# Performance work log

Measured on AMD Instinct MI355X. Metric: run time of the kernel, lower is better.

The kernel has to match this reference:

```python
"""Two layers of a hybrid chunk-causal streaming encoder, one inference step for two request groups.

Layer: x += 0.5*SwiGLU1(RMSNorm(x)); x += W_out[concat(diffattn | multiscale pool | short gated conv)](RMSNorm(x)) with one combined
input projection W_in; x += 0.5*SwiGLU2(RMSNorm(x)). Final RMSNorm.

Inputs:
  x_prompt (BATCH, SEQ, D_MODEL), positions 0..SEQ-1, no history
  x_sample (DEC_BATCH, DEC_SEQ, D_MODEL), positions PAST_LEN..PAST_LEN+DEC_SEQ-1
  cache_k, cache_v (DEPTH, DEC_BATCH, PAST_LEN, A_HEADS, 2*A_HEAD_DIM): rotated keys [k1|k2] and values
  state_pool (DEPTH, DEC_BATCH, POOL_HIST, B_WIDTH): last 15 pooling-mixer input rows
  state_conv (DEPTH, DEC_BATCH, CONV_W-1, C_WIDTH): last 2 gated conv input rows
Returns (y_prompt, y_sample, k_prompt, v_prompt, pool_prompt, conv_prompt, k_sample, v_sample, pool_sample, conv_sample):
  y_prompt (BATCH, SEQ, D_MODEL); y_sample (DEC_BATCH, DEC_SEQ, D_MODEL)
  k_prompt, v_prompt (DEPTH, BATCH, SEQ, A_HEADS, 2*A_HEAD_DIM)
  pool_prompt (DEPTH, BATCH, POOL_HIST, B_WIDTH); conv_prompt (DEPTH, BATCH, CONV_W-1, C_WIDTH)
  k_sample, v_sample (DEPTH, DEC_BATCH, DEC_SEQ, A_HEADS, 2*A_HEAD_DIM)
  pool_sample (DEPTH, DEC_BATCH, POOL_HIST, B_WIDTH); conv_sample (DEPTH, DEC_BATCH, CONV_W-1, C_WIDTH)
"""
import math
import jax, jax.numpy as jnp
from jax import lax


D_MODEL = 1024
BATCH = 8
SEQ = 2048
DEPTH = 2
DEC_BATCH = 8
DEC_SEQ = 32
PAST_LEN = 4096

CHUNK = 64
QBLK = 128
D_MIX = D_MODEL
A_WIDTH = D_MIX // 2
A_HEAD_DIM = 64
A_HEADS = A_WIDTH // (2 * A_HEAD_DIM)
A_VDIM = 2 * A_HEAD_DIM
ATTN_SCALE = A_HEAD_DIM ** -0.5
B_WIDTH = D_MIX // 4
POOL_WINDOWS = (2, 4, 8, 16)
N_POOL_GROUPS = len(POOL_WINDOWS)
POOL_GROUP = B_WIDTH // N_POOL_GROUPS
POOL_HIST = max(POOL_WINDOWS) - 1
C_WIDTH = D_MIX // 4
CONV_W = 3
D_FF = 2816
ROPE_THETA = 10000.0
EPS = 1e-6
NEG_INF = -1e30
D_IN = 3 * A_WIDTH + B_WIDTH + 3 * C_WIDTH
SPLITS = [A_WIDTH, 2 * A_WIDTH, 3 * A_WIDTH, 3 * A_WIDTH + B_WIDTH,
          3 * A_WIDTH + B_WIDTH + C_WIDTH, 3 * A_WIDTH + B_WIDTH + 2 * C_WIDTH]


F32 = jnp.float32


def rmsnorm(x, g):
    xf = x.astype(F32)
    y = xf * lax.rsqrt(jnp.mean(xf * xf, axis=-1, keepdims=True) + EPS)
    return (y * g.astype(F32)).astype(x.dtype)


def swiglu(x, wg, wu, wd):
    return (jax.nn.silu(x @ wg) * (x @ wu)) @ wd


def rope(x, pos):
    half = A_HEAD_DIM // 2
    inv = jnp.power(ROPE_THETA, -jnp.arange(half, dtype=F32) / half)
    ang = pos.astype(F32)[:, None] * inv[None, :]
    cos = jnp.cos(ang)[None, :, None, None, :]
    sin = jnp.sin(ang)[None, :, None, None, :]
    xf = x.astype(F32)
    x1, x2 = xf[..., :half], xf[..., half:]
    return jnp.concatenate([x1 * cos - x2 * sin, x2 * cos + x1 * sin], axis=-1).astype(x.dtype)


def diff_attend(q, k, v, mask, lam):
    s = jnp.einsum('bqhcd,bkhcd->bhcqk', q.astype(F32), k) * ATTN_SCALE
    if mask is not None:
        s = jnp.where(mask, s, NEG_INF)
    p = jax.nn.softmax(s, axis=-1)
    a = p[:, :, 0] - lam * p[:, :, 1]
    return jnp.einsum('bhqk,bkhe->bqhe', a, v)


def pool_mix(u_ext, pos, w_pool, scale):
    bsz, tot, _ = u_ext.shape
    t = tot - POOL_HIST
    uf = u_ext.astype(F32)
    cs = jnp.concatenate([jnp.zeros((bsz, 1, B_WIDTH), F32), jnp.cumsum(uf, axis=1)], axis=1)
    cur = uf[:, POOL_HIST:]
    outs = []
    for gi, w in enumerate(POOL_WINDOWS):
        lo, hi = gi * POOL_GROUP, (gi + 1) * POOL_GROUP
        wsum = cs[:, POOL_HIST + 1:, lo:hi] - cs[:, POOL_HIST + 1 - w:POOL_HIST + 1 - w + t, lo:hi]
        cnt = jnp.minimum(pos + 1, w).astype(F32)[None, :, None]
        outs.append(wsum / cnt - cur[..., lo:hi])
    d = jnp.stack(outs, axis=2)
    y = jnp.einsum('btgc,gce->btge', d, w_pool.astype(F32)).reshape(bsz, t, B_WIDTH)
    return (y * scale.astype(F32)).astype(u_ext.dtype)


def short_conv(v_ext, w):
    t = v_ext.shape[1] - (CONV_W - 1)
    y = w[0] * v_ext[:, 0:t]
    for j in range(1, CONV_W):
        y = y + w[j] * v_ext[:, j:j + t]
    return y


def run_trunk(x, pos, cache_k, cache_v, state_pool, state_conv, p):
    bsz, t, _ = x.shape
    new_k, new_v, new_pool, new_conv = [], [], [], []
    for l in range(DEPTH):
        h = rmsnorm(x, p['norm_ffn1'][l])
        x = x + 0.5 * swiglu(h, p['ffn1_gate'][l], p['ffn1_up'][l], p['ffn1_down'][l])
        h = rmsnorm(x, p['norm_mix'][l])
        z = h @ p['w_in'][l]
        q, k, v, u, hc, bg, cg = jnp.split(z, SPLITS, axis=-1)
        q = rope(q.reshape(bsz, t, A_HEADS, 2, A_HEAD_DIM), pos)
        k = rope(k.reshape(bsz, t, A_HEADS, 2, A_HEAD_DIM), pos)
        v = v.reshape(bsz, t, A_HEADS, A_VDIM)
        lam_init = 0.8 - 0.6 * math.exp(-0.3 * l)
        lq1, lk1 = p['lambda_q1'][l].astype(F32), p['lambda_k1'][l].astype(F32)
        lq2, lk2 = p['lambda_q2'][l].astype(F32), p['lambda_k2'][l].astype(F32)
        lam = jnp.exp(jnp.sum(lq1 * lk1)) - jnp.exp(jnp.sum(lq2 * lk2)) + lam_init
        cv = cg * hc
        if cache_k is None:
            kf, vf = k.astype(F32), v.astype(F32)
            nblk = t // QBLK
            qb = q.reshape(bsz, nblk, QBLK, A_HEADS, 2, A_HEAD_DIM).swapaxes(0, 1)
            key_chunk = jnp.arange(t) // CHUNK

            def blk(args):
                qi, bi = args
                q_chunk = (bi * QBLK + jnp.arange(QBLK)) // CHUNK
                mask = key_chunk[None, :] <= q_chunk[:, None]
                return diff_attend(qi, kf, vf, mask, lam)

            o = lax.map(blk, (qb, jnp.arange(nblk)))
            o = o.swapaxes(0, 1).reshape(bsz, t, A_HEADS, A_VDIM)
            pool_ext = jnp.concatenate([jnp.zeros((bsz, POOL_HIST, B_WIDTH), u.dtype), u], axis=1)
            conv_ext = jnp.concatenate([jnp.zeros((bsz, CONV_W - 1, C_WIDTH), cv.dtype), cv], axis=1)
        else:
            past = cache_k.shape[2]
            ck = cache_k[l].reshape(bsz, past, A_HEADS, 2, A_HEAD_DIM)
            k_all = jnp.concatenate([ck.astype(F32), k.astype(F32)], axis=1)
            v_all = jnp.concatenate([cache_v[l].astype(F32), v.astype(F32)], axis=1)
            o = diff_attend(q, k_all, v_all, None, lam)
            pool_ext = jnp.concatenate([state_pool[l].astype(u.dtype), u], axis=1)
            conv_ext = jnp.concatenate([state_conv[l].astype(cv.dtype), cv], axis=1)
        o = rmsnorm(o, p['subln'][l]) * (1.0 - lam_init)
        y_attn = o.reshape(bsz, t, A_WIDTH).astype(x.dtype)
        y_pool = pool_mix(pool_ext, pos, p['pool_w'][l], p['pool_scale'][l])
        y_conv = bg * short_conv(conv_ext, p['conv_w'][l])
        mix = jnp.concatenate([y_attn, y_pool, y_conv], axis=-1) @ p['w_out'][l]
        x = x + mix
        h = rmsnorm(x, p['norm_ffn2'][l])
        x = x + 0.5 * swiglu(h, p['ffn2_gate'][l], p['ffn2_up'][l], p['ffn2_down'][l])
        new_k.append(k.reshape(bsz, t, A_HEADS, 2 * A_HEAD_DIM))
        new_v.append(v)
        new_pool.append(pool_ext[:, -POOL_HIST:])
        new_conv.append(conv_ext[:, -(CONV_W - 1):])
    x = rmsnorm(x, p['final_norm'])
    return x, jnp.stack(new_k), jnp.stack(new_v), jnp.stack(new_pool), jnp.stack(new_conv)


def setup_inputs(seed: int = 0) -> dict:
    key = jax.random.key(seed)
    ks = jax.random.split(key, 32)

    def nrm(k, shape, s):
        return jax.random.normal(k, shape, F32) * s

    def gain(k, shape):
        return 1.0 + 0.1 * jax.random.normal(k, shape, F32)

    return {
        'x_prompt': nrm(ks[0], (BATCH, SEQ, D_MODEL), 1.0),
        'x_sample': nrm(ks[1], (DEC_BATCH, DEC_SEQ, D_MODEL), 1.0),
        'cache_k': nrm(ks[2], (DEPTH, DEC_BATCH, PAST_LEN, A_HEADS, 2 * A_HEAD_DIM), 1.0),
        'cache_v': nrm(ks[3], (DEPTH, DEC_BATCH, PAST_LEN, A_HEADS, A_VDIM), 1.0),
        'state_pool': nrm(ks[4], (DEPTH, DEC_BATCH, POOL_HIST, B_WIDTH), 1.0),
        'state_conv': nrm(ks[5], (DEPTH, DEC_BATCH, CONV_W - 1, C_WIDTH), 1.0),
        'norm_ffn1': gain(ks[6], (DEPTH, D_MODEL)),
        'ffn1_gate': nrm(ks[7], (DEPTH, D_MODEL, D_FF), D_MODEL ** -0.5),
        'ffn1_up': nrm(ks[8], (DEPTH, D_MODEL, D_FF), D_MODEL ** -0.5),
        'ffn1_down': nrm(ks[9], (DEPTH, D_FF, D_MODEL), D_FF ** -0.5),
        'norm_mix': gain(ks[10], (DEPTH, D_MODEL)),
        'w_in': nrm(ks[11], (DEPTH, D_MODEL, D_IN), D_MODEL ** -0.5),
        'lambda_q1': nrm(ks[12], (DEPTH, A_HEAD_DIM), 0.1),
        'lambda_k1': nrm(ks[13], (DEPTH, A_HEAD_DIM), 0.1),
        'lambda_q2': nrm(ks[14], (DEPTH, A_HEAD_DIM), 0.1),
        'lambda_k2': nrm(ks[15], (DEPTH, A_HEAD_DIM), 0.1),
        'subln': gain(ks[16], (DEPTH, A_VDIM)),
        'pool_w': nrm(ks[17], (DEPTH, N_POOL_GROUPS, POOL_GROUP, POOL_GROUP), POOL_GROUP ** -0.5),
        'pool_scale': gain(ks[18], (DEPTH, B_WIDTH)),
        'conv_w': nrm(ks[19], (DEPTH, CONV_W, C_WIDTH), CONV_W ** -0.5),
        'w_out': nrm(ks[20], (DEPTH, D_MIX, D_MODEL), D_MIX ** -0.5),
        'norm_ffn2': gain(ks[21], (DEPTH, D_MODEL)),
        'ffn2_gate': nrm(ks[22], (DEPTH, D_MODEL, D_FF), D_MODEL ** -0.5),
        'ffn2_up': nrm(ks[23], (DEPTH, D_MODEL, D_FF), D_MODEL ** -0.5),
        'ffn2_down': nrm(ks[24], (DEPTH, D_FF, D_MODEL), D_FF ** -0.5),
        'final_norm': gain(ks[25], (D_MODEL,)),
    }


def reference(x_prompt, x_sample, cache_k, cache_v, state_pool, state_conv,
              norm_ffn1, ffn1_gate, ffn1_up, ffn1_down, norm_mix, w_in,
              lambda_q1, lambda_k1, lambda_q2, lambda_k2, subln, pool_w, pool_scale, conv_w,
              w_out, norm_ffn2, ffn2_gate, ffn2_up, ffn2_down, final_norm):
    p = {
        'norm_ffn1': norm_ffn1, 'ffn1_gate': ffn1_gate, 'ffn1_up': ffn1_up, 'ffn1_down': ffn1_down,
        'norm_mix': norm_mix, 'w_in': w_in,
        'lambda_q1': lambda_q1, 'lambda_k1': lambda_k1, 'lambda_q2': lambda_q2, 'lambda_k2': lambda_k2,
        'subln': subln, 'pool_w': pool_w, 'pool_scale': pool_scale, 'conv_w': conv_w, 'w_out': w_out,
        'norm_ffn2': norm_ffn2, 'ffn2_gate': ffn2_gate, 'ffn2_up': ffn2_up, 'ffn2_down': ffn2_down,
        'final_norm': final_norm,
    }
    pos_prompt = jnp.arange(x_prompt.shape[1], dtype=jnp.int32)
    pos_sample = PAST_LEN + jnp.arange(x_sample.shape[1], dtype=jnp.int32)
    y_prompt, k_prompt, v_prompt, pool_prompt, conv_prompt = run_trunk(
        x_prompt, pos_prompt, None, None, None, None, p)
    y_sample, k_sample, v_sample, pool_sample, conv_sample = run_trunk(
        x_sample, pos_sample, cache_k, cache_v, state_pool, state_conv, p)
    return (y_prompt, y_sample, k_prompt, v_prompt, pool_prompt, conv_prompt,
            k_sample, v_sample, pool_sample, conv_sample)
```

## Files before the change

kernel.hip:

```cpp
#include <hip/hip_runtime.h>
#include <hip/hip_cooperative_groups.h>
#include <cstdio>
#include <cstdint>
namespace pg8 {
#define PG8_LAS __attribute__((address_space(3)))
typedef unsigned short bf16_t;
typedef short bf16x8 __attribute__((ext_vector_type(8)));
typedef float f32x4 __attribute__((ext_vector_type(4)));
typedef unsigned u32x4 __attribute__((ext_vector_type(4)));
constexpr int BM = 256, BK = 64, HALF = 128, HTB = HALF * BK * 2  , STAGE_BYTES = 8 * HTB, NXCD = 8, WGM = 8;

__host__ __device__ __forceinline__ int lds_byte(int r, int c) { const int st = (r >> 4) * 2 + (c >> 5), rr = r & 15, cc = c & 31, ob = rr * 64 + cc * 2; return st * 1024 + (ob ^ (((ob >> 9) & 1) << 5)); }
__host__ __device__ __forceinline__ void stage_rc(int b, int& R, int& C) { const int st = b / 1024, sb = b % 1024, swz = sb ^ (((sb >> 9) & 1) << 5); R = (st >> 1) * 16 + swz / 64; C = (st & 1) * 32 + (swz % 64) / 2; }
__host__ __device__ __forceinline__ int perm32(int rho) { const int n = rho >> 4, i = rho & 15; return 8 * (i >> 2) + 4 * n + (i & 3); }

struct Unit { int pm, pn; };
struct Gemm { const bf16_t* A; const bf16_t* Bt; int M, N, K; };

struct StaticOrder {
    int nM, nN, nwg, G, c;
    __host__ __device__ __forceinline__ void init(int M, int N, int G_, int c_) { nM = M / BM; nN = N / BM; nwg = nM * nN; G = G_; c = c_; }
    __host__ __device__ __forceinline__ bool next(int i, Unit& u) const {
        const long L = (long)i * G + c; if (L >= nwg) return false;
        int wgid = (int)L; { const int q = nwg / NXCD, r = nwg % NXCD, xcd = wgid % NXCD, off = wgid / NXCD; wgid = (xcd < r ? xcd * (q + 1) : r * (q + 1) + (xcd - r) * q) + off; }
// ... 576 lines not shown
}
#define LDS_WAIT() asm volatile("s_waitcnt lgkmcnt(0)" ::: "memory")

struct Params { const float* in[26]; float* out; unsigned char* ws; };
typedef const __attribute__((address_space(4))) unsigned char* karg_ptr;
__device__ __forceinline__ karg_ptr kargs() { karg_ptr k = (karg_ptr)__builtin_amdgcn_kernarg_segment_ptr(); asm volatile("" : "+s"(k)); return k; }
__device__ __forceinline__ const float* KIN(int i) { return *(const float* const __attribute__((address_space(4)))*)(kargs() + 8 * i); }
__device__ __forceinline__ float* KOUT() { return *(float* const __attribute__((address_space(4)))*)(kargs() + 8 * 26); }
__device__ __forceinline__ unsigned char* KWS() { return *(unsigned char* const __attribute__((address_space(4)))*)(kargs() + 8 * 27); }

template <int MODE> __device__ __forceinline__ int wmap(int nl, int row_off) {
    if (MODE == 0) return row_off + nl;
    if (MODE == 1) return (nl >> 7) * 256 + (nl & 127) + row_off;
    const int u = nl >> 8, lc = nl & 255, A = lc >> 6, n = (lc >> 5) & 1, B = (lc >> 4) & 1, f = lc & 15;
    return u * 256 + 128 * (A >> 1) + 32 * (2 * (A & 1) + B) + 16 * n + f;
}
template <int MODE> __device__ __forceinline__ void transpose_item(const float* W, int K, int N, bf16* WT, int row_off, LAS float* scr, int item, int lane) {
    const int nblk = N / 32, kb = item / nblk, nb = item % nblk, k0 = 64 * kb, n0 = 32 * nb;
#pragma unroll 8
    for (int i = 0; i < 32; ++i) { const int kk = 2 * i + (lane >> 5); scr[kk * 33 + (lane & 31)] = W[(size_t)(k0 + kk) * N + n0 + (lane & 31)]; }
    LDS_WAIT(); asm volatile("" ::: "memory");
    const int c = lane & 7;
#pragma unroll
    for (int j = 0; j < 4; ++j) { const int n = (lane >> 3) + 8 * j; const LAS float* s = scr + (8 * c) * 33 + n;
        v4u o; o.x = pk2(s[0 * 33], s[1 * 33]); o.y = pk2(s[2 * 33], s[3 * 33]); o.z = pk2(s[4 * 33], s[5 * 33]); o.w = pk2(s[6 * 33], s[7 * 33]);
        *(v4u*)(WT + (size_t)wmap<MODE>(n0 + n, row_off) * K + k0 + 8 * c) = o; }
    LDS_WAIT(); asm volatile("" ::: "memory");
}
__device__ __forceinline__ void prologue(LAS unsigned char* lds, int gw, int NGW, int wave, int lane) {
    LAS float* scr = (LAS float*)(lds + wave * 16384);
    constexpr int I_F = 16 * 88, I_IN = 16 * 80, I_OUT = 16 * 32, I_L = 6 * I_F + I_IN + I_OUT;
    for (int it = gw; it < 2 * I_L; it += NGW) {
        const int l = it / I_L; int r = it % I_L;
        unsigned char* wl = KWS() + WS_W + (size_t)l * WL;
        if (r < I_F) { transpose_item<1>(KIN(7) + (size_t)l * D * FF, D, FF, (bf16*)(wl + W_GU1), 0, scr, r, lane); continue; } r -= I_F;
        if (r < I_F) { transpose_item<1>(KIN(8) + (size_t)l * D * FF, D, FF, (bf16*)(wl + W_GU1), 128, scr, r, lane); continue; } r -= I_F;
        if (r < I_F) { transpose_item<0>(KIN(9) + (size_t)l * D * FF, FF, D, (bf16*)(wl + W_D1), 0, scr, r, lane); continue; } r -= I_F;
        if (r < I_IN) { transpose_item<2>(KIN(11) + (size_t)l * D * DIN, D, DIN, (bf16*)(wl + W_IN), 0, scr, r, lane); continue; } r -= I_IN;
        if (r < I_OUT) { transpose_item<0>(KIN(20) + (size_t)l * D * D, D, D, (bf16*)(wl + W_OUT), 0, scr, r, lane); continue; } r -= I_OUT;
        if (r < I_F) { transpose_item<1>(KIN(22) + (size_t)l * D * FF, D, FF, (bf16*)(wl + W_GU2), 0, scr, r, lane); continue; } r -= I_F;
        if (r < I_F) { transpose_item<1>(KIN(23) + (size_t)l * D * FF, D, FF, (bf16*)(wl + W_GU2), 128, scr, r, lane); continue; } r -= I_F;
        transpose_item<0>(KIN(24) + (size_t)l * D * FF, FF, D, (bf16*)(wl + W_D2), 0, scr, r, lane);
    }
    float* rope = (float*)(KWS() + WS_ROPE);
    for (int i = gw * 64 + lane; i < 2080 * 32; i += NGW * 64) {
        const int pr = i >> 5, d = i & 31; const int pos = pr < 2048 ? pr : 4096 + (pr - 2048);
        const float inv = exp2f(-(float)d * (13.287712379549449f / 32.0f));
        const float ang = (float)pos * inv;
        const double rev = (double)ang * 0.15915494309189535; const float fr = (float)(rev - __builtin_rint(rev));
        rope[pr * 64 + d] = __builtin_amdgcn_cosf(fr); rope[pr * 64 + 32 + d] = __builtin_amdgcn_sinf(fr);
    }
    bf16* pwt_ = (bf16*)(KWS() + WS_POOLWT);
    for (int i = gw * 64 + lane; i < 2 * 4 * 64 * 64; i += NGW * 64) {
        const int c = i & 63, e = (i >> 6) & 63, lg = i >> 12;
        pwt_[i] = (bf16)(pk2(KIN(17)[(size_t)lg * 4096 + c * 64 + e], 0.f) & 0xffffu);
    }
}
template <bool FINAL> __device__ __forceinline__ void norm_rows(const float* srcP, const float* srcS, const float* g, bf16* H, float* outf, int gw, int NGW, int lane) {
    const f32x4* g4 = (const f32x4*)g + lane;
    f32x4 gv[4];
#pragma unroll
    for (int j = 0; j < 4; ++j) gv[j] = g4[64 * j];
    for (int m = gw; m < M; m += NGW) {
        const float* xr = (m < MP) ? srcP + (size_t)m * D : srcS + (size_t)(m - MP) * D;
        const f32x4* x4 = (const f32x4*)xr + lane;
        f32x4 v[4]; float s = 0.f;
#pragma unroll
        for (int j = 0; j < 4; ++j) { v[j] = x4[64 * j]; s += (v[j].x * v[j].x + v[j].y * v[j].y) + (v[j].z * v[j].z + v[j].w * v[j].w); }
        const float rstd = 1.0f / sqrtf(wave_sum(s) * (1.0f / D) + EPS);
        if (FINAL) {
            f32x4* o4 = (f32x4*)(outf + (size_t)m * D) + lane;
#pragma unroll
            for (int j = 0; j < 4; ++j) o4[64 * j] = v[j] * rstd * gv[j];
        } else {
            v2u* o2 = (v2u*)(H + (size_t)m * D) + lane;
#pragma unroll
            for (int j = 0; j < 4; ++j) { const f32x4 y = v[j] * rstd * gv[j]; v2u w; w.x = pk2(y.x, y.y); w.y = pk2(y.z, y.w); o2[64 * j] = w; }
        }
    }
}
__device__ __forceinline__ f32x16 mfma32(bf16x8 a, bf16x8 b, f32x16 c) { return __builtin_amdgcn_mfma_f32_32x32x16_bf16(a, b, c, 0, 0, 0); }


template <bool BASE16, int K> __device__ __forceinline__ void skinny_gemm(LAS unsigned char* lds, const bf16* A, const bf16* Bt, const void* base, bf16* out, float scale, bf16* hb, float* yout, const float* gain,
                                            unsigned* slots, unsigned* cnt8, int vcu, int G, int tid) {
    const int lane = tid & 63, r32 = lane & 31, hi = lane >> 5, wid = __builtin_amdgcn_readfirstlane(tid >> 6);
    LAS float* R = (LAS float*)lds;
    __syncthreads();
    for (int tile = vcu; tile < 256; tile += G) {
        const int rt = tile >> 5, ct = tile & 31, kw = K >> 3, k0 = wid * kw;
        const bf16* ap = A + (size_t)(rt * 32 + r32) * K + k0 + hi * 8; const bf16* bp = Bt + (size_t)(ct * 32 + r32) * K + k0 + hi * 8;
        f32x16 acc;
#pragma unroll
        for (int r = 0; r < 16; ++r) acc[r] = 0.f;
        constexpr int NST = K / 128, UB = (NST % 11 == 0) ? 11 : 8;
#pragma unroll 1
        for (int s0 = 0; s0 < NST; s0 += UB) { bf16x8 av[UB], bw[UB];
#pragma unroll
            for (int j = 0; j < UB; ++j) { av[j] = *(const bf16x8*)(ap + (s0 + j) * 16); bw[j] = *(const bf16x8*)(bp + (s0 + j) * 16); }
#pragma unroll
            for (int j = 0; j < UB; ++j) acc = mfma32(av[j], bw[j], acc); }
#pragma unroll
        for (int r = 0; r < 16; ++r) R[(wid * 32 + crow(r, hi)) * 32 + r32] = acc[r];
        __syncthreads();
        const int e = tid * 2, row = e >> 5, col = e & 31; f32x2 s = {0.f, 0.f};
#pragma unroll
        for (int w = 0; w < 8; ++w) s += *(const LAS f32x2*)(R + (w * 32 + row) * 32 + col);
        const size_t o = (size_t)(rt * 32 + row) * 1024 + ct * 32 + col; f32x2 bv; if (BASE16) { const unsigned bw = *(const unsigned*)((const bf16*)base + o); bv.x = bf2f(bw & 0xffff); bv.y = bf2f(bw >> 16); } else bv = *(const f32x2*)((const float*)base + o);
        const f32x2 v = bv + s * scale;
        if (out) *(unsigned*)(out + o) = pk2(v.x, v.y);
        float ss = v.x * v.x + v.y * v.y; ss += swz_xor<1>(ss); ss += swz_xor<2>(ss); ss += swz_xor<4>(ss); ss += swz_xor<8>(ss);
        if ((tid & 15) == 0) __hip_atomic_store(slots + (size_t)(rt * 32 + row) * 32 + ct, __builtin_bit_cast(unsigned, ss), __ATOMIC_RELAXED, __HIP_MEMORY_SCOPE_AGENT);
        asm volatile("s_waitcnt vmcnt(0)" ::: "memory");
        __syncthreads();
        if (tid == 0) {
            __hip_atomic_fetch_add(cnt8 + 64 * rt, 1u, __ATOMIC_RELAXED, __HIP_MEMORY_SCOPE_AGENT);
            unsigned spins = 0;
            while (__hip_atomic_load(cnt8 + 64 * rt, __ATOMIC_RELAXED, __HIP_MEMORY_SCOPE_AGENT) < 32u) { __builtin_amdgcn_s_sleep(2); if (++spins > (1u << 22)) break; }
            __builtin_amdgcn_fence(__ATOMIC_ACQUIRE, "agent");
            asm volatile("s_waitcnt vmcnt(0)" ::: "memory");
        }
        __syncthreads();
        { const unsigned* sl = slots + (size_t)(rt * 32 + row) * 32 + (tid & 15) * 2;
          float tot = __builtin_bit_cast(float, __hip_atomic_load(sl, __ATOMIC_RELAXED, __HIP_MEMORY_SCOPE_AGENT)) + __builtin_bit_cast(float, __hip_atomic_load(sl + 1, __ATOMIC_RELAXED, __HIP_MEMORY_SCOPE_AGENT));
          tot += swz_xor<1>(tot); tot += swz_xor<2>(tot); tot += swz_xor<4>(tot); tot += swz_xor<8>(tot);
          const float r = 1.0f / sqrtf(tot * (1.0f / 1024.0f) + EPS);
          const f32x2 gv = *(const f32x2*)(gain + ct * 32 + col); const f32x2 y = v * r * gv;
          if (hb) *(unsigned*)(hb + o) = pk2(y.x, y.y); else *(f32x2*)(yout + o) = y; }
        __syncthreads();
    }
}

__device__ __forceinline__ void sample_piece(LAS unsigned char* lds, int pc, int l, const bf16* Qb, const float* cache_k, const float* cache_v, const float* knew, const float* vnew, float* OPART, float* MLP, int tid) {
    const int lane = tid & 63, r32 = lane & 31, hi = lane >> 5, wid = __builtin_amdgcn_readfirstlane(tid >> 6);
    const int b = pc >> 5, h = (pc >> 3) & 3, s = pc & 7;
    const bf16* qrow = Qb + (size_t)(MP + b * 32 + r32) * 512 + h * 128 + hi * 8;
    LAS float* ML = (LAS float*)lds;
    LAS float* FAC = (LAS float*)(lds + 4096);
    LAS float* OX = (LAS float*)(lds + 8192);
    const bool extra = (s == 7) && (wid == 7);
    const size_t off = ((size_t)((l * 8 + b) * 4096 + (s * 8 + wid) * 64)) * 512 + h * 128;
    const size_t offx = ((size_t)(l * 8 + b) * 32) * 512 + h * 128;
    const float* Kt = cache_k + off; const float* Vt = cache_v + off; const float* Kx = knew + offx; const float* Vx = vnew + offx;
    float mrow[2], lrow[2]; bf16x8 pw[2][6];
#pragma unroll
    for (int c = 0; c < 2; ++c) {
        bf16x8 qf[4];
#pragma unroll
        for (int d0 = 0; d0 < 4; ++d0) qf[d0] = *(const bf16x8*)(qrow + c * 64 + d0 * 16);
        f32x16 sc[3];
#pragma unroll
        for (int kvb = 0; kvb < 3; ++kvb) {
            if (kvb < 2 || extra) {
                f32x16 a;
#pragma unroll
                for (int r = 0; r < 16; ++r) a[r] = 0.f;
                const float* kp = (kvb < 2 ? Kt + (size_t)(kvb * 32 + r32) * 512 : Kx + (size_t)r32 * 512) + c * 64 + hi * 8;
#pragma unroll
                for (int d0 = 0; d0 < 4; ++d0) { const f32x4 x0 = *(const f32x4*)(kp + d0 * 16), x1 = *(const f32x4*)(kp + d0 * 16 + 4); a = mfma32(pack8(x0, x1), qf[d0], a); }
                sc[kvb] = a;
            } else {
#pragma unroll
                for (int r = 0; r < 16; ++r) sc[kvb][r] = -1e30f;
            }
        }
        float mx = -1e30f;
#pragma unroll
        for (int r = 0; r < 16; ++r) mx = fmaxf(mx, fmaxf(fmaxf(sc[0][r], sc[1][r]), sc[2][r]));
        mx = xhalf_max(mx);
        float sum = 0.f;
#pragma unroll
        for (int kvb = 0; kvb < 3; ++kvb)
#pragma unroll
            for (int r = 0; r < 16; ++r) { const float pv = __builtin_amdgcn_exp2f(sc[kvb][r] - mx); sc[kvb][r] = pv; sum += pv; }
        sum = xhalf_sum(sum);
        mrow[c] = mx; lrow[c] = sum;
#pragma unroll
        for (int kvb = 0; kvb < 3; ++kvb)
#pragma unroll
            for (int hf = 0; hf < 2; ++hf) { v4u w; w.x = pk2(sc[kvb][8 * hf + 0], sc[kvb][8 * hf + 1]); w.y = pk2(sc[kvb][8 * hf + 2], sc[kvb][8 * hf + 3]);
                w.z = pk2(sc[kvb][8 * hf + 4], sc[kvb][8 * hf + 5]); w.w = pk2(sc[kvb][8 * hf + 6], sc[kvb][8 * hf + 7]); pw[c][2 * kvb + hf] = __builtin_bit_cast(bf16x8, w); }
    }
    asm volatile("" ::: "memory");
    f32x16 o[2][4];
#pragma unroll
    for (int c = 0; c < 2; ++c)
#pragma unroll
        for (int eb = 0; eb < 4; ++eb)
#pragma unroll
            for (int r = 0; r < 16; ++r) o[c][eb][r] = 0.f;
#pragma unroll
    for (int ks = 0; ks < 6; ++ks) {
        if (ks < 4 || extra) {
#pragma unroll
            for (int eb = 0; eb < 4; ++eb) {
                const float* vp = (ks < 4 ? Vt + (size_t)(ks * 16 + 4 * hi) * 512 : Vx + (size_t)((ks - 4) * 16 + 4 * hi) * 512) + eb * 32 + r32;
                f32x4 x0, x1;
                x0.x = vp[0 * 512]; x0.y = vp[1 * 512]; x0.z = vp[2 * 512]; x0.w = vp[3 * 512];
                x1.x = vp[8 * 512]; x1.y = vp[9 * 512]; x1.z = vp[10 * 512]; x1.w = vp[11 * 512];
                const bf16x8 vf = pack8(x0, x1);
                o[0][eb] = mfma32(pw[0][ks], vf, o[0][eb]); o[1][eb] = mfma32(pw[1][ks], vf, o[1][eb]);
            }
        }
    }
    if (hi == 0) {
#pragma unroll
        for (int c = 0; c < 2; ++c) { ML[((wid * 2 + c) * 32 + r32) * 2 + 0] = mrow[c]; ML[((wid * 2 + c) * 32 + r32) * 2 + 1] = lrow[c]; }
    }
    __syncthreads();
    const int pidx = s;
    if (tid < 64) {
        const int c = tid >> 5, q = tid & 31; float mw[8], lw[8]; float Mx = -1e30f;
#pragma unroll
// ... 274 lines not shown
    unsigned sum, cnt, mine, sp = 0u;
    for (;;) {
        sum = 0u; cnt = 0u; mine = 0u;
#pragma unroll
        for (unsigned j = 0; j < 16; ++j) { const unsigned c = xb_ld(&bar[XB_XCNT(j)]); sum += c; cnt += (c > 0u) ? 1u : 0u; mine = (j == x) ? c : mine; }
        if (sum == G) break;
        __builtin_amdgcn_s_sleep(1);
        if ((++sp & 255u) == 0u) { if (xb_ld(&bar[XB_TMO])) break; if (sp > XB_SPIN_CAP) { atomicAdd(&bar[XB_TMO], 1u); break; } }
    }
    nloc = mine > 0u ? mine : 1u; nx = cnt > 0u ? cnt : 1u;
}
__device__ __forceinline__ void xcd_barrier(unsigned* bar, unsigned x, volatile LAS unsigned* st) {
    asm volatile("s_waitcnt vmcnt(0)" ::: "memory");
    __syncthreads();
    if (threadIdx.x == 0) {
        __builtin_amdgcn_s_waitcnt(0);
        unsigned nloc = st[0], nx = st[1];
        if (nloc == 0u) { xcd_barrier_complete(bar, x, nloc, nx); st[0] = nloc; st[1] = nx; }
        const unsigned old = xb_add(&bar[XB_XSUB(x)], 1u);
        const unsigned gen = old / nloc;
        if (old + 1u == (gen + 1u) * nloc) {
            __builtin_amdgcn_fence(__ATOMIC_RELEASE, "agent");
            asm volatile("s_waitcnt vmcnt(0)" ::: "memory");
            const unsigned og = xb_add(&bar[XB_TOP], 1u);
            const unsigned tg = og / nx;
            if (og + 1u == (tg + 1u) * nx) xb_add(&bar[XB_TOPGEN], 1u);
            else XB_SPIN(xb_ld(&bar[XB_TOPGEN]) == tg, bar);
            __builtin_amdgcn_fence(__ATOMIC_ACQUIRE, "agent");
            xb_add(&bar[XB_XGEN(x)], 1u);
            asm volatile("s_waitcnt vmcnt(0)" ::: "memory");
        } else {
            XB_SPIN(xb_ld(&bar[XB_XGEN(x)]) == gen, bar);
            __builtin_amdgcn_fence(__ATOMIC_ACQUIRE, "agent");
            asm volatile("s_waitcnt vmcnt(0)" ::: "memory");
        }
    }
    __syncthreads();
}
#define CG_SYNC() do { asm volatile("s_waitcnt vmcnt(0) lgkmcnt(0)" ::: "memory"); grid.sync(); asm volatile("" ::: "memory"); } while (0)
#define GRID_SYNC() xcd_barrier((unsigned*)KWS() + 4096, xcc, (volatile LAS unsigned*)(lds + LDS_BYTES - 64))
__global__ void __launch_bounds__(NWAVES * 64, 2) mega_fwd(Params p) {
    extern __shared__ __attribute__((aligned(16))) unsigned char lds_raw[];
    LAS unsigned char* lds = (LAS unsigned char*)lds_raw;
    cg::grid_group grid = cg::this_grid();
    const int tid = threadIdx.x, lane = tid & 63, wave = __builtin_amdgcn_readfirstlane(tid >> 6);
    const int G = gridDim.x; const int bx = blockIdx.x; const int vcu0 = (G % 8 == 0) ? (bx % 8) * (G / 8) + bx / 8 : bx;
    const int NGW = G * NWAVES;
#define X ((bf16*)(ws + WS_X))
#define H ((bf16*)(ws + WS_H))
#define MIX ((bf16*)(ws + WS_MIX))
#define ACT ((bf16*)(ws + WS_ACT))
#define Qb ((bf16*)(ws + WS_QB))
#define Kb ((bf16*)(ws + WS_KB))
#define Vb ((bf16*)(ws + WS_VB))
#define Zb ((bf16*)(ws + WS_ZB))
#define Ob ((bf16*)(ws + WS_OB))
#define OPART ((float*)(ws + WS_OPART))
#define MLP ((float*)(ws + WS_ML))
#define pwt ((const bf16*)(ws + WS_POOLWT))
    if (tid < 16) ((LAS unsigned*)(lds + LDS_BYTES - 64))[tid] = 0u;
    const unsigned xcc = xb_xcc_id();
    if (tid == 0) (void)xb_add((unsigned*)KWS() + 4096 + XB_XCNT(xcc), 1u);
    __syncthreads();
    { const int gw = vcu0 * NWAVES + wave; prologue(lds, gw, NGW, wave, lane);
      norm_rows<false>(KIN(0), KIN(1), KIN(6), (bf16*)(KWS() + WS_H), nullptr, gw, NGW, lane); }
    CG_SYNC();
#define FRESH_IDS() int tid = threadIdx.x; asm volatile("" : "+v"(tid)); const int lane = tid & 63, wave = __builtin_amdgcn_readfirstlane(tid >> 6); int vcu = vcu0; asm volatile("" : "+s"(vcu)); const int gw = vcu * NWAVES + wave; (void)lane; (void)gw; (void)wave
#define CNT(nid, idx) ((unsigned*)(ws + CTL_CNT) + (size_t)((nid) * 80 + (idx)) * 64)
#pragma unroll 1
    for (int step = 0; step < 4; ++step) {
        const int l = step >> 1, f = step & 1;
        const bool first = (step == 0);
        { FRESH_IDS(); unsigned char* const ws = KWS(); unsigned char* const wl = ws + WS_W + (size_t)l * WL;
          pg8::Gemm g{H, (const bf16*)(wl + (f ? W_GU2 : W_GU1)), M, 2 * FF, D}; pg8::StaticOrder S; S.init(M, 2 * FF, G, bx);
          pg8::EpiSwiGLU E{ACT, FF};
          pg8::gemm_phase<pg8::EpiSwiGLU, pg8::StaticOrder, true, true>(lds, g, S, E); }
        GRID_SYNC();
        { FRESH_IDS(); unsigned char* const ws = KWS(); unsigned char* const wl = ws + WS_W + (size_t)l * WL;
          const bool last = (step == 3);
          const float* const gn = last ? KIN(25) : (f ? KIN(6) + (l + 1) * D : KIN(10) + l * D);
          const int nid = step * 2;
          float* const yo = KOUT() + OFF_Y;
          pg8::Gemm g{ACT, (const bf16*)(wl + (f ? W_D2 : W_D1)), MP, D, FF}; pg8::StaticOrder S; S.init(MP, D, G, bx);
          { pg8::Unit u0; const int pm0 = S.next(0, u0) ? u0.pm : 0;
            if (first) { pg8::EpiResidNorm<false> E{KIN(0), X, 0.5f, H, yo, gn, (unsigned*)(ws + WS_SLOTP), CNT(nid, pm0)};
                         pg8::gemm_phase<pg8::EpiResidNorm<false>, pg8::StaticOrder, false, true>(lds, g, S, E); }
            else { pg8::EpiResidNorm<true> E{X, last ? nullptr : X, 0.5f, last ? nullptr : H, yo, gn, (unsigned*)(ws + WS_SLOTP), CNT(nid, pm0)};
                   pg8::gemm_phase<pg8::EpiResidNorm<true>, pg8::StaticOrder, false, true>(lds, g, S, E); } }
          if (first) skinny_gemm<false, FF>(lds, ACT + (size_t)MP * FF, (const bf16*)(wl + W_D1), KIN(1), X + (size_t)MP * D, 0.5f, H + (size_t)MP * D, yo + (size_t)MP * D, gn, (unsigned*)(ws + WS_SLOTS), CNT(nid, 64), vcu, G, tid);
          else skinny_gemm<true, FF>(lds, ACT + (size_t)MP * FF, (const bf16*)(wl + (f ? W_D2 : W_D1)), X + (size_t)MP * D, last ? nullptr : X + (size_t)MP * D, 0.5f,
                      last ? nullptr : H + (size_t)MP * D, yo + (size_t)MP * D, gn, (unsigned*)(ws + WS_SLOTS), CNT(nid, 64), vcu, G, tid); }
        if (step == 3) break;
        GRID_SYNC();
        if (f == 0) {
            { FRESH_IDS(); unsigned char* const ws = KWS(); unsigned char* const wl = ws + WS_W + (size_t)l * WL;
              pg8::Gemm g{H, (const bf16*)(wl + W_IN), M, DIN, D}; pg8::StaticOrder S; S.init(M, DIN, G, bx);
              pg8::EpiWin E{ws, KOUT(), l, C2};
              pg8::gemm_phase<pg8::EpiWin, pg8::StaticOrder, true, true>(lds, g, S, E); }
            GRID_SYNC();
#pragma unroll 1
            for (int slot = 0; slot < 2; ++slot) {
              if (((slot ^ vcu0) & 1) == 0) {
                FRESH_IDS(); unsigned char* const ws = KWS();
                for (int i = 0; i < 4; ++i) {
                  const int L = i * G + vcu; if (L >= 1024) break;
                  const int bh = (L & 255) >> 1, sI = L & 1, ii = L >> 8;
                  const int qb = sI == 0 ? (ii == 0 ? 7 : ii == 1 ? 0 : ii == 2 ? 4 : 3) : (ii == 0 ? 6 : ii == 1 ? 1 : ii == 2 ? 5 : 2);
                  const int b = bh >> 4, vh = bh & 15, hh = vh >> 2, c = (vh >> 1) & 1, hf = vh & 1;
                  attn_body::attn_unit<8>(b, qb, (const attn_body::bf16*)(Qb + (hh * 2 + c) * 64), (const attn_body::bf16*)(Kb + (hh * 2 + c) * 64), (const attn_body::bf16*)(Vb + hh * 128 + hf * 64),
                                          (attn_body::bf16*)(Ob + c * 512 + hh * 128 + hf * 64), (char*)lds_raw);
                }
              } else {
                FRESH_IDS(); unsigned char* const ws = KWS(); float* const outp = KOUT();
                for (int pc = vcu; pc < 256; pc += G)
                  sample_piece(lds, pc, l, Qb, KIN(2), KIN(3), outp + OFF_KS, outp + OFF_VS, OPART, MLP, tid);
              }
              __syncthreads();
            }
            { FRESH_IDS(); unsigned char* const ws = KWS(); float* const outp = KOUT();
              for (int tl = vcu; tl < 264; tl += G)
                poolconv_tile(lds, tl, l, Zb, MIX, KIN(4), KIN(5), pwt, KIN(18), KIN(19), outp + OFF_CP, outp + OFF_CS, tid); }
            GRID_SYNC();
            { FRESH_IDS(); unsigned char* const ws = KWS();
              combine_phase(l, Ob, OPART, MLP, MIX, gw, NGW, lane); }
            GRID_SYNC();
            { FRESH_IDS(); unsigned char* const ws = KWS(); unsigned char* const wl = ws + WS_W + (size_t)l * WL;
              const float* const gn = KIN(21) + l * D; const int nid = step * 2 + 1;
              pg8::Gemm g{MIX, (const bf16*)(wl + W_OUT), MP, D, D}; pg8::StaticOrder S; S.init(MP, D, G, bx);
              { pg8::Unit u0; const int pm0 = S.next(0, u0) ? u0.pm : 0;
                pg8::EpiResidNorm<true> E{X, X, 1.0f, H, nullptr, gn, (unsigned*)(ws + WS_SLOTP), CNT(nid, pm0)};
                pg8::gemm_phase<pg8::EpiResidNorm<true>, pg8::StaticOrder, false, true>(lds, g, S, E); }
              skinny_gemm<true, D>(lds, MIX + (size_t)MP * D, (const bf16*)(wl + W_OUT), X + (size_t)MP * D, X + (size_t)MP * D, 1.0f, H + (size_t)MP * D, nullptr, gn,
                          (unsigned*)(ws + WS_SLOTS), CNT(nid, 64), vcu, G, tid); }
            GRID_SYNC();
        }
    }
}

extern "C" void kernel_launch(void* const* d_in, const int* in_sizes, int n_in, void* d_out, int out_size, void* d_ws, size_t ws_size, hipStream_t stream) {
    static int grid = 0;
    if (grid == 0) {
        if (n_in != 26 || (size_t)out_size != OUT_TOTAL || ws_size < WS_END) { fprintf(stderr, "kernel_launch: unexpected problem shape: n_in %d out %d ws %zu\n", n_in, out_size, ws_size); grid = -1; return; }
        int dev = 0, cus = 0, per_cu = 0;
        if (hipGetDevice(&dev) != hipSuccess || hipDeviceGetAttribute(&cus, hipDeviceAttributeMultiprocessorCount, dev) != hipSuccess) { grid = -1; return; }
        if (hipFuncSetAttribute((const void*)mega_fwd, hipFuncAttributeMaxDynamicSharedMemorySize, LDS_BYTES) != hipSuccess) { fprintf(stderr, "kernel_launch: hipFuncSetAttribute failed\n"); grid = -1; return; }
        if (hipOccupancyMaxActiveBlocksPerMultiprocessor(&per_cu, (const void*)mega_fwd, NWAVES * 64, LDS_BYTES) != hipSuccess || per_cu < 1) { fprintf(stderr, "kernel_launch: occupancy query says %d\n", per_cu); per_cu = 1; }
        (void)hipGetLastError();
        grid = cus * per_cu;
    }
    if (grid < 0) return;
    if (hipMemsetAsync(d_ws, 0, CTL_BYTES, stream) != hipSuccess) { fprintf(stderr, "kernel_launch: memset failed\n"); return; }
    Params p{};
    for (int i = 0; i < 26; ++i) p.in[i] = (const float*)d_in[i];
    p.out = (float*)d_out; p.ws = (unsigned char*)d_ws;
    void* args[] = {&p};
    const hipError_t e = hipLaunchCooperativeKernel((const void*)mega_fwd, dim3(grid), dim3(NWAVES * 64), args, LDS_BYTES, stream);
    if (e != hipSuccess) fprintf(stderr, "kernel_launch: cooperative launch failed: %s (grid %d)\n", hipGetErrorString(e), grid);
}
```

Measured before the change: 1.913 ms.

## Split skinny decode GEMM into compute and norm halves around the prompt GEMM

Splits the small sample-row GEMM with its residual-plus-RMSNorm epilogue into two parts. The matmul and partial-sum publication now run before the large prompt GEMM phase, and the spin-wait on the row counter plus the normalisation run after it. The pre-norm values are held in LDS at a fixed offset. This hides the cross-workgroup wait behind the big GEMM instead of stalling at the end. It assumes one skinny tile per workgroup (tile = vcu) and that the PARK region at offset 131072 survives gemm_phase's LDS use. If fewer than 256 workgroups exist, some tiles are skipped.

```diff
diff --git a/kernel.hip b/kernel.hip
--- a/kernel.hip
+++ b/kernel.hip
@@ -682,53 +682,62 @@
 __device__ __forceinline__ f32x16 mfma32(bf16x8 a, bf16x8 b, f32x16 c) { return __builtin_amdgcn_mfma_f32_32x32x16_bf16(a, b, c, 0, 0, 0); }
 
 
-template <bool BASE16, int K> __device__ __forceinline__ void skinny_gemm(LAS unsigned char* lds, const bf16* A, const bf16* Bt, const void* base, bf16* out, float scale, bf16* hb, float* yout, const float* gain,
-                                            unsigned* slots, unsigned* cnt8, int vcu, int G, int tid) {
+template <bool BASE16, int K> __device__ __forceinline__ void skinny_part1(LAS unsigned char* lds, const bf16* A, const bf16* Bt, const void* base, bf16* out, float scale,
+                                            unsigned* slots, unsigned* cnt8, int tile, int tid) {
     const int lane = tid & 63, r32 = lane & 31, hi = lane >> 5, wid = __builtin_amdgcn_readfirstlane(tid >> 6);
     LAS float* R = (LAS float*)lds;
-    __syncthreads();
-    for (int tile = vcu; tile < 256; tile += G) {
-        const int rt = tile >> 5, ct = tile & 31, kw = K >> 3, k0 = wid * kw;
-        const bf16* ap = A + (size_t)(rt * 32 + r32) * K + k0 + hi * 8; const bf16* bp = Bt + (size_t)(ct * 32 + r32) * K + k0 + hi * 8;
-        f32x16 acc;
-#pragma unroll
-        for (int r = 0; r < 16; ++r) acc[r] = 0.f;
-        constexpr int NST = K / 128, UB = (NST % 11 == 0) ? 11 : 8;
+    LAS float* PARK = (LAS float*)(lds + 131072);
+    const int rt = tile >> 5, ct = tile & 31, kw = K >> 3, k0 = wid * kw;
+    const int e = tid * 2, row = e >> 5, col = e & 31;
+    const size_t o = (size_t)(rt * 32 + row) * 1024 + ct * 32 + col;
+    f32x2 bv; if (BASE16) { const unsigned bw = *(const unsigned*)((const bf16*)base + o); bv.x = bf2f(bw & 0xffff); bv.y = bf2f(bw >> 16); } else bv = *(const f32x2*)((const float*)base + o);
+    const bf16* ap = A + (size_t)(rt * 32 + r32) * K + k0 + hi * 8; const bf16* bp = Bt + (size_t)(ct * 32 + r32) * K + k0 + hi * 8;
+    f32x16 acc;
+#pragma unroll
+    for (int r = 0; r < 16; ++r) acc[r] = 0.f;
+    constexpr int NST = K / 128, UB = (NST % 11 == 0) ? 11 : 8;
 #pragma unroll 1
-        for (int s0 = 0; s0 < NST; s0 += UB) { bf16x8 av[UB], bw[UB];
-#pragma unroll
-            for (int j = 0; j < UB; ++j) { av[j] = *(const bf16x8*)(ap + (s0 + j) * 16); bw[j] = *(const bf16x8*)(bp + (s0 + j) * 16); }
-#pragma unroll
-            for (int j = 0; j < UB; ++j) acc = mfma32(av[j], bw[j], acc); }
-#pragma unroll
-        for (int r = 0; r < 16; ++r) R[(wid * 32 + crow(r, hi)) * 32 + r32] = acc[r];
-        __syncthreads();
-        const int e = tid * 2, row = e >> 5, col = e & 31; f32x2 s = {0.f, 0.f};
-#pragma unroll
-        for (int w = 0; w < 8; ++w) s += *(const LAS f32x2*)(R + (w * 32 + row) * 32 + col);
-        const size_t o = (size_t)(rt * 32 + row) * 1024 + ct * 32 + col; f32x2 bv; if (BASE16) { const unsigned bw = *(const unsigned*)((const bf16*)base + o); bv.x = bf2f(bw & 0xffff); bv.y = bf2f(bw >> 16); } else bv = *(const f32x2*)((const float*)base + o);
-        const f32x2 v = bv + s * scale;
-        if (out) *(unsigned*)(out + o) = pk2(v.x, v.y);
-        float ss = v.x * v.x + v.y * v.y; ss += swz_xor<1>(ss); ss += swz_xor<2>(ss); ss += swz_xor<4>(ss); ss += swz_xor<8>(ss);
-        if ((tid & 15) == 0) __hip_atomic_store(slots + (size_t)(rt * 32 + row) * 32 + ct, __builtin_bit_cast(unsigned, ss), __ATOMIC_RELAXED, __HIP_MEMORY_SCOPE_AGENT);
+    for (int s0 = 0; s0 < NST; s0 += UB) { bf16x8 av[UB], bw[UB];
+#pragma unroll
+        for (int j = 0; j < UB; ++j) { av[j] = *(const bf16x8*)(ap + (s0 + j) * 16); bw[j] = *(const bf16x8*)(bp + (s0 + j) * 16); }
+#pragma unroll
+        for (int j = 0; j < UB; ++j) acc = mfma32(av[j], bw[j], acc); }
+    __syncthreads();
+#pragma unroll
+    for (int r = 0; r < 16; ++r) R[(wid * 32 + crow(r, hi)) * 32 + r32] = acc[r];
+    __syncthreads();
+    f32x2 s = {0.f, 0.f};
+#pragma unroll
+    for (int w = 0; w < 8; ++w) s += *(const LAS f32x2*)(R + (w * 32 + row) * 32 + col);
+    const f32x2 v = bv + s * scale;
+    float ss = v.x * v.x + v.y * v.y; ss += swz_xor<1>(ss); ss += swz_xor<2>(ss); ss += swz_xor<4>(ss); ss += swz_xor<8>(ss);
+    if ((tid & 15) == 0) __hip_atomic_store(slots + (size_t)(rt * 32 + row) * 32 + ct, __builtin_bit_cast(unsigned, ss), __ATOMIC_RELAXED, __HIP_MEMORY_SCOPE_AGENT);
+    *(LAS f32x2*)(PARK + tid * 2) = v;
+    asm volatile("s_waitcnt vmcnt(0)" ::: "memory");
+    __syncthreads();
+    if (tid == 0) __hip_atomic_fetch_add(cnt8 + 64 * rt, 1u, __ATOMIC_RELAXED, __HIP_MEMORY_SCOPE_AGENT);
+    if (out) *(unsigned*)(out + o) = pk2(v.x, v.y);
+    __syncthreads();
+}
+__device__ __forceinline__ void skinny_part2(LAS unsigned char* lds, bf16* hb, float* yout, const float* gain, unsigned* slots, unsigned* cnt8, int tile, int tid) {
+    LAS float* PARK = (LAS float*)(lds + 131072);
+    const int rt = tile >> 5, ct = tile & 31, e = tid * 2, row = e >> 5, col = e & 31;
+    const size_t o = (size_t)(rt * 32 + row) * 1024 + ct * 32 + col;
+    if (tid == 0) {
+        unsigned spins = 0;
+        while (__hip_atomic_load(cnt8 + 64 * rt, __ATOMIC_RELAXED, __HIP_MEMORY_SCOPE_AGENT) < 32u) { __builtin_amdgcn_s_sleep(2); if (++spins > (1u << 22)) break; }
+        __builtin_amdgcn_fence(__ATOMIC_ACQUIRE, "agent");
         asm volatile("s_waitcnt vmcnt(0)" ::: "memory");
-        __syncthreads();
-        if (tid == 0) {
-            __hip_atomic_fetch_add(cnt8 + 64 * rt, 1u, __ATOMIC_RELAXED, __HIP_MEMORY_SCOPE_AGENT);
-            unsigned spins = 0;
-            while (__hip_atomic_load(cnt8 + 64 * rt, __ATOMIC_RELAXED, __HIP_MEMORY_SCOPE_AGENT) < 32u) { __builtin_amdgcn_s_sleep(2); if (++spins > (1u << 22)) break; }
-            __builtin_amdgcn_fence(__ATOMIC_ACQUIRE, "agent");
-            asm volatile("s_waitcnt vmcnt(0)" ::: "memory");
-        }
-        __syncthreads();
-        { const unsigned* sl = slots + (size_t)(rt * 32 + row) * 32 + (tid & 15) * 2;
-          float tot = __builtin_bit_cast(float, __hip_atomic_load(sl, __ATOMIC_RELAXED, __HIP_MEMORY_SCOPE_AGENT)) + __builtin_bit_cast(float, __hip_atomic_load(sl + 1, __ATOMIC_RELAXED, __HIP_MEMORY_SCOPE_AGENT));
-          tot += swz_xor<1>(tot); tot += swz_xor<2>(tot); tot += swz_xor<4>(tot); tot += swz_xor<8>(tot);
-          const float r = 1.0f / sqrtf(tot * (1.0f / 1024.0f) + EPS);
-          const f32x2 gv = *(const f32x2*)(gain + ct * 32 + col); const f32x2 y = v * r * gv;
-          if (hb) *(unsigned*)(hb + o) = pk2(y.x, y.y); else *(f32x2*)(yout + o) = y; }
-        __syncthreads();
-    }
+    }
+    __syncthreads();
+    const unsigned* sl = slots + (size_t)(rt * 32 + row) * 32 + (tid & 15) * 2;
+    float tot = __builtin_bit_cast(float, __hip_atomic_load(sl, __ATOMIC_RELAXED, __HIP_MEMORY_SCOPE_AGENT)) + __builtin_bit_cast(float, __hip_atomic_load(sl + 1, __ATOMIC_RELAXED, __HIP_MEMORY_SCOPE_AGENT));
+    tot += swz_xor<1>(tot); tot += swz_xor<2>(tot); tot += swz_xor<4>(tot); tot += swz_xor<8>(tot);
+    const float r = 1.0f / sqrtf(tot * (1.0f / 1024.0f) + EPS);
+    const f32x2 v = *(const LAS f32x2*)(PARK + tid * 2);
+    const f32x2 gv = *(const f32x2*)(gain + ct * 32 + col); const f32x2 y = v * r * gv;
+    if (hb) *(unsigned*)(hb + o) = pk2(y.x, y.y); else *(f32x2*)(yout + o) = y;
+    __syncthreads();
 }
 
 __device__ __forceinline__ void sample_piece(LAS unsigned char* lds, int pc, int l, const bf16* Qb, const float* cache_k, const float* cache_v, const float* knew, const float* vnew, float* OPART, float* MLP, int tid) {
@@ -1169,14 +1178,14 @@
           const int nid = step * 2;
           float* const yo = KOUT() + OFF_Y;
           pg8::Gemm g{ACT, (const bf16*)(wl + (f ? W_D2 : W_D1)), MP, D, FF}; pg8::StaticOrder S; S.init(MP, D, G, bx);
+          if (first) skinny_part1<false, FF>(lds, ACT + (size_t)MP * FF, (const bf16*)(wl + W_D1), KIN(1), X + (size_t)MP * D, 0.5f, (unsigned*)(ws + WS_SLOTS), CNT(nid, 64), vcu, tid);
+          else skinny_part1<true, FF>(lds, ACT + (size_t)MP * FF, (const bf16*)(wl + (f ? W_D2 : W_D1)), X + (size_t)MP * D, last ? nullptr : X + (size_t)MP * D, 0.5f, (unsigned*)(ws + WS_SLOTS), CNT(nid, 64), vcu, tid);
           { pg8::Unit u0; const int pm0 = S.next(0, u0) ? u0.pm : 0;
             if (first) { pg8::EpiResidNorm<false> E{KIN(0), X, 0.5f, H, yo, gn, (unsigned*)(ws + WS_SLOTP), CNT(nid, pm0)};
                          pg8::gemm_phase<pg8::EpiResidNorm<false>, pg8::StaticOrder, false, true>(lds, g, S, E); }
             else { pg8::EpiResidNorm<true> E{X, last ? nullptr : X, 0.5f, last ? nullptr : H, yo, gn, (unsigned*)(ws + WS_SLOTP), CNT(nid, pm0)};
                    pg8::gemm_phase<pg8::EpiResidNorm<true>, pg8::StaticOrder, false, true>(lds, g, S, E); } }
-          if (first) skinny_gemm<false, FF>(lds, ACT + (size_t)MP * FF, (const bf16*)(wl + W_D1), KIN(1), X + (size_t)MP * D, 0.5f, H + (size_t)MP * D, yo + (size_t)MP * D, gn, (unsigned*)(ws + WS_SLOTS), CNT(nid, 64), vcu, G, tid);
-          else skinny_gemm<true, FF>(lds, ACT + (size_t)MP * FF, (const bf16*)(wl + (f ? W_D2 : W_D1)), X + (size_t)MP * D, last ? nullptr : X + (size_t)MP * D, 0.5f,
-                      last ? nullptr : H + (size_t)MP * D, yo + (size_t)MP * D, gn, (unsigned*)(ws + WS_SLOTS), CNT(nid, 64), vcu, G, tid); }
+          skinny_part2(lds, last ? nullptr : H + (size_t)MP * D, yo + (size_t)MP * D, gn, (unsigned*)(ws + WS_SLOTS), CNT(nid, 64), vcu, tid); }
         if (step == 3) break;
         GRID_SYNC();
         if (f == 0) {
@@ -1214,11 +1223,11 @@
             { FRESH_IDS(); unsigned char* const ws = KWS(); unsigned char* const wl = ws + WS_W + (size_t)l * WL;
               const float* const gn = KIN(21) + l * D; const int nid = step * 2 + 1;
               pg8::Gemm g{MIX, (const bf16*)(wl + W_OUT), MP, D, D}; pg8::StaticOrder S; S.init(MP, D, G, bx);
+              skinny_part1<true, D>(lds, MIX + (size_t)MP * D, (const bf16*)(wl + W_OUT), X + (size_t)MP * D, X + (size_t)MP * D, 1.0f, (unsigned*)(ws + WS_SLOTS), CNT(nid, 64), vcu, tid);
               { pg8::Unit u0; const int pm0 = S.next(0, u0) ? u0.pm : 0;
                 pg8::EpiResidNorm<true> E{X, X, 1.0f, H, nullptr, gn, (unsigned*)(ws + WS_SLOTP), CNT(nid, pm0)};
                 pg8::gemm_phase<pg8::EpiResidNorm<true>, pg8::StaticOrder, false, true>(lds, g, S, E); }
-              skinny_gemm<true, D>(lds, MIX + (size_t)MP * D, (const bf16*)(wl + W_OUT), X + (size_t)MP * D, X + (size_t)MP * D, 1.0f, H + (size_t)MP * D, nullptr, gn,
-                          (unsigned*)(ws + WS_SLOTS), CNT(nid, 64), vcu, G, tid); }
+              skinny_part2(lds, H + (size_t)MP * D, nullptr, gn, (unsigned*)(ws + WS_SLOTS), CNT(nid, 64), vcu, tid); }
             GRID_SYNC();
         }
     }
```

After: 1.900 ms. Within noise of the previous version (-0.7%).
